# Kernel tuning notes

Measured on AMD Instinct MI355X. Metric: run time of the kernel, lower is better.

## Reference

```python
"""Two layers of a chunk-causal hybrid streaming-encoder trunk.

Each layer = (parallel-branch token-mixer sub-layer) then (squared-ReLU MLP sub-layer),
both with DeepNorm post-normalisation x <- LN(alpha*x + gate_c * sublayer(u)) and
adaLN conditioning (shift/scale/gate from the per-sequence vector c).
Token-mixer branches (all read the same modulated, normalised input u):
  A multi-scale causal pooling (windows 2/4/8/16, cumulative-sum form, minus token)
  B chunked attention over own chunk + 8 previous chunks with clipped relative bias
  C Conformer convolution module (GLU -> causal depthwise conv 31 -> LN -> swish)
Branches are projected to D_MODEL, merged with per-channel sigmoid gates, then one
output projection.
Inputs: x (BATCH, SEQ, D_MODEL), c (BATCH, D_MODEL), per-layer weights stacked on a
leading DEPTH axis. Output: (BATCH, SEQ, D_MODEL).
"""
import jax, jax.numpy as jnp
from jax import lax
import numpy as np

D_MODEL = 1024
BATCH = 8
SEQ = 4096
DEPTH = 2

CHUNK = 64
POOL_WINDOWS = (2, 4, 8, 16)
POOL_GROUP = 64
D_POOL = POOL_GROUP * len(POOL_WINDOWS)
N_HEADS = 8
HEAD_DIM = 64
D_ATTN = N_HEADS * HEAD_DIM
N_PREV_CHUNKS = 8
BAND = (N_PREV_CHUNKS + 1) * CHUNK
REL_CLIP = 128
N_REL = 2 * REL_CLIP + 1
D_CONV = 256
CONV_WIDTH = 31
D_FF = 4 * D_MODEL
N_BRANCH = 3
IN_SIZES = (D_POOL, D_ATTN, D_ATTN, D_ATTN, 2 * D_CONV, N_BRANCH * D_MODEL)
IN_SPLITS = tuple(int(v) for v in np.cumsum(IN_SIZES)[:-1])
D_IN = int(sum(IN_SIZES))
ALPHA = (2.0 * DEPTH) ** 0.25
BETA = (8.0 * DEPTH) ** -0.25
LN_EPS = 1e-5
NEG_INF = -1e30


def layer_norm(x, g=None, b=None):
    xf = x.astype(jnp.float32)
    mu = jnp.mean(xf, axis=-1, keepdims=True)
    var = jnp.mean(jnp.square(xf - mu), axis=-1, keepdims=True)
    y = (xf - mu) * lax.rsqrt(var + LN_EPS)
    if g is not None:
        y = y * g.astype(jnp.float32) + b.astype(jnp.float32)
    return y.astype(x.dtype)


def pool_mixer(a, w_pool, pool_scale):
    B, S, _ = a.shape
    t = jnp.arange(S)
    outs = []
    for gi, w in enumerate(POOL_WINDOWS):
        xg = a[..., gi * POOL_GROUP:(gi + 1) * POOL_GROUP].astype(jnp.float32)
        cs = jnp.cumsum(xg, axis=1)
        cs_lag = jnp.pad(cs, ((0, 0), (w, 0), (0, 0)))[:, :S]
        count = jnp.minimum(t + 1, w).astype(jnp.float32)[None, :, None]
        outs.append((cs - cs_lag) / count - xg)
    p = jnp.stack(outs, axis=2).astype(a.dtype)
    p = jnp.einsum('bsgc,gcd->bsgd', p, w_pool).reshape(B, S, D_POOL)
    return p * pool_scale


def chunk_attention(q, k, v, rel_bias):
    B, S, _ = q.shape
    nc = S // CHUNK
    q = q.reshape(B, nc, CHUNK, N_HEADS, HEAD_DIM) * (HEAD_DIM ** -0.5)
    pad = ((0, 0), (N_PREV_CHUNKS * CHUNK, 0), (0, 0))
    kc = jnp.pad(k, pad).reshape(B, nc + N_PREV_CHUNKS, CHUNK, N_HEADS, HEAD_DIM)
    vc = jnp.pad(v, pad).reshape(B, nc + N_PREV_CHUNKS, CHUNK, N_HEADS, HEAD_DIM)
    band_idx = jnp.arange(nc)[:, None] + jnp.arange(N_PREV_CHUNKS + 1)[None, :]
    kb = kc[:, band_idx].reshape(B, nc, BAND, N_HEADS, HEAD_DIM)
    vb = vc[:, band_idx].reshape(B, nc, BAND, N_HEADS, HEAD_DIM)
    s = jnp.einsum('bnqhd,bnkhd->bnhqk', q, kb).astype(jnp.float32)
    qi = jnp.arange(CHUNK)[:, None]
    kj = jnp.arange(BAND)[None, :]
    rel = jnp.clip(N_PREV_CHUNKS * CHUNK + qi - kj, -REL_CLIP, REL_CLIP) + REL_CLIP
    bias = rel_bias[:, rel].astype(jnp.float32)
    key_pos = jnp.arange(nc)[:, None] * CHUNK + kj - N_PREV_CHUNKS * CHUNK
    valid = (key_pos >= 0)[None, :, None, None, :]
    s = jnp.where(valid, s + bias[None, None], NEG_INF)
    p = jax.nn.softmax(s, axis=-1).astype(vb.dtype)
    o = jnp.einsum('bnhqk,bnkhd->bnqhd', p, vb)
    return o.reshape(B, S, D_ATTN)


def conv_module(cin, conv_w, conv_b, ln_g, ln_b):
    h = cin[..., :D_CONV] * jax.nn.sigmoid(cin[..., D_CONV:])
    h = jnp.pad(h, ((0, 0), (CONV_WIDTH - 1, 0), (0, 0)))
    h = lax.conv_general_dilated(h, conv_w[:, None, :].astype(h.dtype), window_strides=(1,),
                                 padding='VALID', dimension_numbers=('NWC', 'WIO', 'NWC'),
                                 feature_group_count=D_CONV) + conv_b
    return jax.nn.silu(layer_norm(h, ln_g, ln_b))


def setup_inputs(seed: int = 0) -> dict:
    key = jax.random.key(seed)
    ks = jax.random.split(key, 26)
    L, D = DEPTH, D_MODEL

    def nrm(k, shape, scale):
        return jax.random.normal(k, shape, jnp.float32) * scale

    return {
        'x': nrm(ks[0], (BATCH, SEQ, D), 1.0),
        'c': nrm(ks[1], (BATCH, D), 1.0),
        'w_ada': nrm(ks[2], (L, D, 6 * D), 0.5 * D ** -0.5),
        'b_ada': nrm(ks[3], (L, 6 * D), 0.02),
        'w_in': nrm(ks[4], (L, D, D_IN), D ** -0.5),
        'b_gate': nrm(ks[5], (L, N_BRANCH * D), 0.1),
        'w_pool': nrm(ks[6], (L, len(POOL_WINDOWS), POOL_GROUP, POOL_GROUP), POOL_GROUP ** -0.5),
        'pool_scale': 1.0 + nrm(ks[7], (L, D_POOL), 0.1),
        'rel_bias': nrm(ks[8], (L, N_HEADS, N_REL), 0.1),
        'conv_w': nrm(ks[9], (L, CONV_WIDTH, D_CONV), CONV_WIDTH ** -0.5),
        'conv_b': nrm(ks[10], (L, D_CONV), 0.02),
        'conv_ln_g': 1.0 + nrm(ks[11], (L, D_CONV), 0.05),
        'conv_ln_b': nrm(ks[12], (L, D_CONV), 0.02),
        'w_br_pool': nrm(ks[13], (L, D_POOL, D), BETA * D_POOL ** -0.5),
        'w_br_attn': nrm(ks[14], (L, D_ATTN, D), BETA * D_ATTN ** -0.5),
        'w_br_conv': nrm(ks[15], (L, D_CONV, D), BETA * D_CONV ** -0.5),
        'w_o': nrm(ks[16], (L, D, D), BETA * D ** -0.5),
        'ln_mix_g': 1.0 + nrm(ks[17], (L, D), 0.05),
        'ln_mix_b': nrm(ks[18], (L, D), 0.02),
        'w_ff1': nrm(ks[19], (L, D, D_FF), D ** -0.5),
        'b_ff1': nrm(ks[20], (L, D_FF), 0.02),
        'w_ff2': nrm(ks[21], (L, D_FF, D), BETA * D_FF ** -0.5),
        'b_ff2': nrm(ks[22], (L, D), 0.02),
        'ln_ff_g': 1.0 + nrm(ks[23], (L, D), 0.05),
        'ln_ff_b': nrm(ks[24], (L, D), 0.02),
    }


def reference(x, c, w_ada, b_ada, w_in, b_gate, w_pool, pool_scale, rel_bias, conv_w, conv_b,
              conv_ln_g, conv_ln_b, w_br_pool, w_br_attn, w_br_conv, w_o, ln_mix_g, ln_mix_b,
              w_ff1, b_ff1, w_ff2, b_ff2, ln_ff_g, ln_ff_b):
    B, S, _ = x.shape
    c_act = jax.nn.silu(c)
    for l in range(DEPTH):
        mod = (c_act @ w_ada[l] + b_ada[l])[:, None, :]
        sh_m, sc_m, g_m, sh_f, sc_f, g_f = jnp.split(mod, 6, axis=-1)

        u = layer_norm(x) * (1 + sc_m) + sh_m
        z = u @ w_in[l]
        z_pool, z_q, z_k, z_v, z_conv, z_gate = jnp.split(z, IN_SPLITS, axis=-1)
        y_pool = pool_mixer(z_pool, w_pool[l], pool_scale[l]) @ w_br_pool[l]
        y_attn = chunk_attention(z_q, z_k, z_v, rel_bias[l]) @ w_br_attn[l]
        y_conv = conv_module(z_conv, conv_w[l], conv_b[l], conv_ln_g[l], conv_ln_b[l]) @ w_br_conv[l]
        gates = jax.nn.sigmoid(z_gate + b_gate[l]).reshape(B, S, N_BRANCH, D_MODEL)
        merged = gates[:, :, 0] * y_pool + gates[:, :, 1] * y_attn + gates[:, :, 2] * y_conv
        mix_out = merged @ w_o[l]
        x = layer_norm(ALPHA * x + g_m * mix_out, ln_mix_g[l], ln_mix_b[l])

        u = layer_norm(x) * (1 + sc_f) + sh_f
        h = jnp.square(jax.nn.relu(u @ w_ff1[l] + b_ff1[l]))
        ff_out = h @ w_ff2[l] + b_ff2[l]
        x = layer_norm(ALPHA * x + g_f * ff_out, ln_ff_g[l], ln_ff_b[l])
    return x
```

## Files before the change

### kernel.hip

```cpp
#include <hip/hip_runtime.h>
#include <hip/hip_cooperative_groups.h>
#include <cstdio>
#include <cstdint>
namespace cg = cooperative_groups;

#ifndef MK_ONE_LAUNCH
#define MK_ONE_LAUNCH 1
#endif

#define LAS __attribute__((address_space(3)))
typedef unsigned short bf16_t;
typedef short bf16x8 __attribute__((ext_vector_type(8)));
typedef float f32x4 __attribute__((ext_vector_type(4)));
typedef float f32x16 __attribute__((ext_vector_type(16)));
typedef unsigned u32x4 __attribute__((ext_vector_type(4)));
typedef unsigned u32x2 __attribute__((ext_vector_type(2)));

constexpr int M = 32768, D = 1024, SEQ = 4096, DFF = 4096, DEPTH = 2;
constexpr int ZM_LD = 1792, ZG_LD = 3072;
constexpr int NWIN = 4864;
constexpr float ALPHA = 1.4142135623730951f;
constexpr float LN_EPS = 1e-5f;
constexpr float LOG2E = 1.4426950408889634f;
constexpr float QSCALE = 0.125f * LOG2E;

constexpr size_t MiB = 1u << 20;
constexpr size_t WS_MOD = 1 * MiB;
constexpr size_t WS_W = 2 * MiB, WS_WL = 31 * MiB;
constexpr size_t W_IN = 0, W_V = 9 * MiB + MiB / 2, W_BP = 10 * MiB + MiB / 2, W_BA = 11 * MiB, W_BC = 12 * MiB, W_O = 12 * MiB + MiB / 2, W_1 = 14 * MiB + MiB / 2, W_2 = 22 * MiB + MiB / 2;
constexpr size_t WS_UB = 64 * MiB;
constexpr size_t WS_ZM = 128 * MiB;
constexpr size_t WS_VT = 240 * MiB;
constexpr size_t WS_ZG = 272 * MiB;
constexpr size_t WS_H = 128 * MiB;
constexpr size_t WS_MG = 128 * MiB;
constexpr size_t WS_END = 464 * MiB;

constexpr int LDS_BYTES = 147456;
constexpr int NPH = 2 + 8 * DEPTH;

typedef float f32x2_t __attribute__((ext_vector_type(2))); typedef __bf16 bf16x2_t __attribute__((ext_vector_type(2)));
__device__ __forceinline__ unsigned cvt_pk_bf16(float lo, float hi) { f32x2_t v = {lo, hi}; bf16x2_t b = __builtin_convertvector(v, bf16x2_t); return __builtin_bit_cast(unsigned, b); }
__device__ __forceinline__ float bf_lo(unsigned u) { return __uint_as_float(u << 16); }
__device__ __forceinline__ float bf_hi(unsigned u) { return __uint_as_float(u & 0xffff0000u); }
__device__ __forceinline__ float sigmoid_f(float x) { return __builtin_amdgcn_rcpf(1.f + __builtin_amdgcn_exp2f(-LOG2E * x)); }
__device__ __forceinline__ unsigned f2bf(float f) { unsigned u = __builtin_bit_cast(unsigned, f); return (u + 0x7fffu + ((u >> 16) & 1u)) >> 16; }
__device__ __forceinline__ float wave_sum(float v) {
#pragma unroll
    for (int o = 1; o < 64; o <<= 1) v += __shfl_xor(v, o);
    return v;
}
#define LDS_WAIT() asm volatile("s_waitcnt lgkmcnt(0)" ::: "memory")

namespace pg8 {
constexpr int BM = 256, BK = 64, HALF = 128, HTB = HALF * BK * 2, STAGE_BYTES = 8 * HTB, NXCD = 8, WGM = 8;
__host__ __device__ __forceinline__ int lds_byte(int r, int c) { const int st = (r >> 4) * 2 + (c >> 5), rr = r & 15, cc = c & 31, ob = rr * 64 + cc * 2; return st * 1024 + (ob ^ (((ob >> 9) & 1) << 5)); }
__host__ __device__ __forceinline__ void stage_rc(int b, int& R, int& C) { const int st = b / 1024, sb = b % 1024, swz = sb ^ (((sb >> 9) & 1) << 5); R = (st >> 1) * 16 + swz / 64; C = (st & 1) * 32 + (swz % 64) / 2; }
__host__ __device__ __forceinline__ int perm32(int rho) { const int n = rho >> 4, i = rho & 15; return 8 * (i >> 2) + 4 * n + (i & 3); }

struct Unit { int pm, pn; };
struct Gemm { const bf16_t* A; const bf16_t* Bt; int M, N, K, lda, ldb; };

struct StaticOrder {
    int nM, nN, nwg, G, c;
    __host__ __device__ void init(int M_, int N_, int G_, int c_) { nM = M_ / BM; nN = N_ / BM; nwg = nM * nN; G = G_; c = c_; }
    __host__ __device__ bool next(int i, Unit& u) const {
        const long L = (long)i * G + c; if (L >= nwg) return false;
        int wgid = (int)L; { const int q = nwg / NXCD, r = nwg % NXCD, xcd = wgid % NXCD, off = wgid / NXCD; wgid = (xcd < r ? xcd * (q + 1) : r * (q + 1) + (xcd - r) * q) + off; }
        const int nig = WGM * nN, gid = wgid / nig, fm = gid * WGM, gsz = (nM - fm) < WGM ? (nM - fm) : WGM;
        u.pm = fm + ((wgid % nig) % gsz); u.pn = (wgid % nig) / gsz; return true;
    }
};

typedef f32x4 Acc[2][2][4][2];

template <class Epi>
__device__ __forceinline__ void gemm_phase(LAS unsigned char* lds, const int tid, const Gemm g, const StaticOrder& S, const Epi& E) {
    const int wid = __builtin_amdgcn_readfirstlane(tid >> 6), lane = tid & 63, wr = wid >> 2, wc = wid & 3, fr = lane & 15, fq = lane >> 4;
    const int K = g.K, nt = K / BK;
    unsigned voffA[2], voffB[2];
#pragma unroll
    for (int i = 0; i < 2; ++i) { int R, C; stage_rc(tid * 16 + i * 8192, R, C); const int Rb = Epi::PERM ? ((R & ~31) + perm32(R & 31)) : R;
        voffA[i] = (unsigned)(R * g.lda + C) * 2u; voffB[i] = (unsigned)(Rb * g.ldb + C) * 2u; }
    const size_t kstep = (size_t)(BK * 2);
    const size_t hA = (size_t)HALF * g.lda * 2, hB = (size_t)HALF * g.ldb * 2;
    const size_t tA = 2 * hA, tB = 2 * hB;
    const unsigned ldsw = (unsigned)wid * 1024u;
    const int aoff = lds_byte(wr * 64 + fr, fq * 8), boff = lds_byte(wc * 32 + fr, fq * 8);
#define PG8_SA(b, h) (((b) * 2 + (h)) * HTB)
#define PG8_SB(b, h) ((4 + (b) * 2 + (h)) * HTB)
#define PG8_STAGE(bufoff, gbase, voff) do { _Pragma("unroll") for (int _i = 0; _i < 2; ++_i) \
        __builtin_amdgcn_global_load_lds((const unsigned*)((const char*)(gbase) + (voff)[_i]), (LAS unsigned*)(lds + (bufoff) + ldsw + _i * 8192), 16, 0, 0); } while (0)
#define PG8_LDA(dst, b, h) do { _Pragma("unroll") for (int m = 0; m < 4; ++m) _Pragma("unroll") for (int k = 0; k < 2; ++k) dst[m][k] = *(const LAS bf16x8*)(lds + PG8_SA(b, h) + aoff + m * 2048 + k * 1024); } while (0)
#define PG8_LDB(dst, b, h) do { _Pragma("unroll") for (int n = 0; n < 2; ++n) _Pragma("unroll") for (int k = 0; k < 2; ++k) dst[n][k] = *(const LAS bf16x8*)(lds + PG8_SB(b, h) + boff + n * 2048 + k * 1024); } while (0)
#define PG8_MMA(ai, bj, At, Bt) do { __builtin_amdgcn_s_setprio(1); _Pragma("unroll") for (int m = 0; m < 4; ++m) _Pragma("unroll") for (int n = 0; n < 2; ++n) _Pragma("unroll") for (int k = 0; k < 2; ++k) \
        acc[ai][bj][m][n] = __builtin_amdgcn_mfma_f32_16x16x32_bf16(Bt[n][k], At[m][k], acc[ai][bj][m][n], 0, 0, 0); __builtin_amdgcn_s_setprio(0); } while (0)
#define PG8_WAIT_V(n) asm volatile("s_waitcnt vmcnt(" #n ")" ::: "memory")
#define PG8_WAIT_L(n) asm volatile("s_waitcnt lgkmcnt(" #n ")" ::: "memory")
#define PG8_BAR __builtin_amdgcn_s_barrier()
#define PG8_SCHED __builtin_amdgcn_sched_barrier(0)
    Unit cur, nxt; int ui = 0;
    if (!S.next(0, cur)) return;
    Acc acc;
#pragma unroll
    for (int a = 0; a < 2; ++a)
#pragma unroll
        for (int b = 0; b < 2; ++b)
#pragma unroll
            for (int m = 0; m < 4; ++m)
#pragma unroll
                for (int n = 0; n < 2; ++n) acc[a][b][m][n] = (f32x4){0.f, 0.f, 0.f, 0.f};
    bf16x8 At[4][2], B0[2][2], B1[2][2];
    const char* cA = (const char*)g.A + (size_t)cur.pm * tA; const char* cB = (const char*)g.Bt + (size_t)cur.pn * tB;
    PG8_STAGE(PG8_SB(0, 0), cB, voffB); PG8_STAGE(PG8_SB(0, 1), cB + hB, voffB); PG8_STAGE(PG8_SA(0, 0), cA, voffA); PG8_STAGE(PG8_SA(0, 1), cA + hA, voffA);
    if (wr == 1) PG8_BAR;
    PG8_WAIT_V(2); PG8_BAR;
    PG8_STAGE(PG8_SB(1, 0), cB + kstep, voffB); PG8_STAGE(PG8_SA(1, 0), cA + kstep, voffA); PG8_STAGE(PG8_SB(1, 1), cB + hB + kstep, voffB);
    PG8_WAIT_V(6); PG8_BAR;
    for (;;) {
        const bool has_next = S.next(ui + 1, nxt);
        const char* nA = has_next ? (const char*)g.A + (size_t)nxt.pm * tA : cA; const char* nB = has_next ? (const char*)g.Bt + (size_t)nxt.pn * tB : cB;
        for (int t = 0; t < nt; t += 2) {
            const bool last = (t == nt - 2);
            const char* a1 = cA + (size_t)(t + 1) * kstep;
            const char* a2 = last ? nA : cA + (size_t)(t + 2) * kstep; const char* b2 = last ? nB : cB + (size_t)(t + 2) * kstep;
            const char* a3 = a2 + kstep; const char* b3 = b2 + kstep;
            PG8_LDB(B0, 0, 0); PG8_LDB(B1, 0, 1); PG8_SCHED; PG8_LDA(At, 0, 0); PG8_STAGE(PG8_SA(1, 1), a1 + hA, voffA);
            PG8_WAIT_V(8); PG8_WAIT_L(0); PG8_BAR; PG8_MMA(0, 0, At, B0); PG8_MMA(0, 1, At, B1); PG8_BAR; PG8_SCHED;
            PG8_LDA(At, 0, 1); PG8_STAGE(PG8_SB(0, 0), b2, voffB); PG8_STAGE(PG8_SB(0, 1), b2 + hB, voffB); PG8_STAGE(PG8_SA(0, 0), a2, voffA);
            PG8_WAIT_V(8); PG8_WAIT_L(0); PG8_BAR; PG8_MMA(1, 0, At, B0); PG8_MMA(1, 1, At, B1); PG8_BAR; PG8_SCHED;
            PG8_LDB(B0, 1, 0); PG8_LDB(B1, 1, 1); PG8_SCHED; PG8_LDA(At, 1, 0); PG8_STAGE(PG8_SA(0, 1), a2 + hA, voffA);
            PG8_WAIT_V(8); PG8_WAIT_L(0); PG8_BAR; PG8_MMA(0, 0, At, B0); PG8_MMA(0, 1, At, B1); PG8_BAR; PG8_SCHED;
            PG8_LDA(At, 1, 1); PG8_STAGE(PG8_SB(1, 0), b3, voffB); PG8_STAGE(PG8_SB(1, 1), b3 + hB, voffB); PG8_STAGE(PG8_SA(1, 0), a3, voffA);
            PG8_WAIT_V(8); PG8_WAIT_L(0); PG8_BAR; PG8_MMA(1, 0, At, B0); PG8_MMA(1, 1, At, B1); PG8_BAR; PG8_SCHED;
        }
        if (wr == 0) PG8_BAR;
        E(acc, cur, wr, wc, fr, fq);
        if (!has_next) break;
#pragma unroll
        for (int a = 0; a < 2; ++a)
#pragma unroll
            for (int b = 0; b < 2; ++b)
#pragma unroll
                for (int m = 0; m < 4; ++m)
#pragma unroll
                    for (int n = 0; n < 2; ++n) acc[a][b][m][n] = (f32x4){0.f, 0.f, 0.f, 0.f};
        cur = nxt; cA = nA; cB = nB; ++ui;
        if (wr == 1) PG8_BAR;
    }
    PG8_WAIT_V(0);
    PG8_BAR;
#undef PG8_SA
#undef PG8_SB
#undef PG8_STAGE
#undef PG8_LDA
#undef PG8_LDB
#undef PG8_MMA
#undef PG8_WAIT_V
#undef PG8_WAIT_L
#undef PG8_BAR
#undef PG8_SCHED
}

struct EpiZ {
    static constexpr bool PERM = true;
    bf16_t* zm; bf16_t* zg; const float* bgate;
    __device__ __forceinline__ void operator()(const Acc& acc, const Unit& u, int wr, int wc, int fr, int fq) const {
        const int row0 = u.pm * BM + wr * 64 + fr;
        if (u.pn < 7) {
            const float sc = (u.pn == 1 || u.pn == 2) ? QSCALE : 1.f;
            const int col0 = u.pn * BM + wc * 32 + 8 * fq;
#pragma unroll
            for (int ai = 0; ai < 2; ++ai)
#pragma unroll
                for (int m = 0; m < 4; ++m) { bf16_t* rowp = zm + (size_t)(row0 + ai * HALF + m * 16) * ZM_LD + col0;
#pragma unroll
                    for (int bj = 0; bj < 2; ++bj) { const f32x4 v0 = acc[ai][bj][m][0] * sc, v1 = acc[ai][bj][m][1] * sc;
                        u32x4 w; w.x = cvt_pk_bf16(v0[0], v0[1]); w.y = cvt_pk_bf16(v0[2], v0[3]); w.z = cvt_pk_bf16(v1[0], v1[1]); w.w = cvt_pk_bf16(v1[2], v1[3]);
                        *(u32x4*)(rowp + bj * HALF) = w; } }
        } else {
            const int col0 = (u.pn - 7) * BM + wc * 32 + 8 * fq;
            f32x4 bv[2][2];
#pragma unroll
            for (int bj = 0; bj < 2; ++bj)
#pragma unroll
                for (int n = 0; n < 2; ++n) bv[bj][n] = *(const f32x4*)(bgate + col0 + bj * HALF + 4 * n);
#pragma unroll
            for (int ai = 0; ai < 2; ++ai)
#pragma unroll
                for (int m = 0; m < 4; ++m) { bf16_t* rowp = zg + (size_t)(row0 + ai * HALF + m * 16) * ZG_LD + col0;
#pragma unroll
                    for (int bj = 0; bj < 2; ++bj) { f32x4 v0 = acc[ai][bj][m][0] + bv[bj][0], v1 = acc[ai][bj][m][1] + bv[bj][1];
#pragma unroll
                        for (int e = 0; e < 4; ++e) { v0[e] = sigmoid_f(v0[e]); v1[e] = sigmoid_f(v1[e]); }
                        u32x4 w; w.x = cvt_pk_bf16(v0[0], v0[1]); w.y = cvt_pk_bf16(v0[2], v0[3]); w.z = cvt_pk_bf16(v1[0], v1[1]); w.w = cvt_pk_bf16(v1[2], v1[3]);
                        *(u32x4*)(rowp + bj * HALF) = w; } }
        }
    }
};
template <int ACT> struct EpiBf16 {
    static constexpr bool PERM = true;
    bf16_t* O; int ldc; const float* bias;
    __device__ __forceinline__ void operator()(const Acc& acc, const Unit& u, int wr, int wc, int fr, int fq) const {
        const int row0 = u.pm * BM + wr * 64 + fr, col0 = u.pn * BM + wc * 32 + 8 * fq;
        f32x4 bv[2][2];
#pragma unroll
        for (int bj = 0; bj < 2; ++bj)
#pragma unroll
            for (int n = 0; n < 2; ++n) bv[bj][n] = ACT ? *(const f32x4*)(bias + col0 + bj * HALF + 4 * n) : (f32x4){0.f, 0.f, 0.f, 0.f};
#pragma unroll
        for (int ai = 0; ai < 2; ++ai)
#pragma unroll
            for (int m = 0; m < 4; ++m) { bf16_t* rowp = O + (size_t)(row0 + ai * HALF + m * 16) * ldc + col0;
#pragma unroll
                for (int bj = 0; bj < 2; ++bj) { f32x4 v0 = acc[ai][bj][m][0] + bv[bj][0], v1 = acc[ai][bj][m][1] + bv[bj][1];
                    if (ACT) {
#pragma unroll
                        for (int e = 0; e < 4; ++e) { const float a = fmaxf(v0[e], 0.f), b = fmaxf(v1[e], 0.f); v0[e] = a * a; v1[e] = b * b; } }
                    u32x4 w; w.x = cvt_pk_bf16(v0[0], v0[1]); w.y = cvt_pk_bf16(v0[2], v0[3]); w.z = cvt_pk_bf16(v1[0], v1[1]); w.w = cvt_pk_bf16(v1[2], v1[3]);
                    *(u32x4*)(rowp + bj * HALF) = w; } }
    }
};
struct EpiGate {
    static constexpr bool PERM = true;
    bf16_t* mg; const bf16_t* zg; int first;
    __device__ __forceinline__ void operator()(const Acc& acc, const Unit& u, int wr, int wc, int fr, int fq) const {
        const int row0 = u.pm * BM + wr * 64 + fr, col0 = u.pn * BM + wc * 32 + 8 * fq;
#pragma unroll
        for (int ai = 0; ai < 2; ++ai)
#pragma unroll
            for (int m = 0; m < 4; ++m) { const size_t r = (size_t)(row0 + ai * HALF + m * 16);
#pragma unroll
                for (int bj = 0; bj < 2; ++bj) {
                    const u32x4 gv = *(const u32x4*)(zg + r * ZG_LD + col0 + bj * HALF);
                    bf16_t* mp = mg + r * D + col0 + bj * HALF;
                    u32x4 ov = (u32x4){0u, 0u, 0u, 0u}; if (!first) ov = *(const u32x4*)mp;
                    const f32x4 a0 = acc[ai][bj][m][0], a1 = acc[ai][bj][m][1];
                    u32x4 w;
                    w.x = cvt_pk_bf16(bf_lo(ov.x) + bf_lo(gv.x) * a0[0], bf_hi(ov.x) + bf_hi(gv.x) * a0[1]);
                    w.y = cvt_pk_bf16(bf_lo(ov.y) + bf_lo(gv.y) * a0[2], bf_hi(ov.y) + bf_hi(gv.y) * a0[3]);
                    w.z = cvt_pk_bf16(bf_lo(ov.z) + bf_lo(gv.z) * a1[0], bf_hi(ov.z) + bf_hi(gv.z) * a1[1]);
                    w.w = cvt_pk_bf16(bf_lo(ov.w) + bf_lo(gv.w) * a1[2], bf_hi(ov.w) + bf_hi(gv.w) * a1[3]);
                    *(u32x4*)mp = w; } }
    }
};
struct EpiRes {
    static constexpr bool PERM = false;
    const float* xin; float* out; const float* gvec; const float* bias;
    __device__ __forceinline__ void operator()(const Acc& acc, const Unit& u, int wr, int wc, int fr, int fq) const {
        const int row0 = u.pm * BM + wr * 64 + fr, col0 = u.pn * BM + wc * 32 + 4 * fq;
        const float* gp = gvec + (size_t)(u.pm >> 4) * 6144;
#pragma unroll
        for (int bj = 0; bj < 2; ++bj)
#pragma unroll
            for (int n = 0; n < 2; ++n) { const int col = col0 + bj * HALF + n * 16;
                const f32x4 gv = *(const f32x4*)(gp + col); const f32x4 bv = bias ? *(const f32x4*)(bias + col) : (f32x4){0.f, 0.f, 0.f, 0.f};
#pragma unroll
                for (int ai = 0; ai < 2; ++ai)
#pragma unroll
                    for (int m = 0; m < 4; ++m) { const size_t off = (size_t)(row0 + ai * HALF + m * 16) * D + col;
                        const f32x4 xv = *(const f32x4*)(xin + off);
                        *(f32x4*)(out + off) = xv * ALPHA + gv * (acc[ai][bj][m][n] + bv); } }
    }
};
}

struct Args { const float* in[25]; float* out; unsigned char* ws; int ph_lo, ph_hi; };
enum { I_X = 0, I_C, I_WADA, I_BADA, I_WIN, I_BGATE, I_WPOOL, I_PSCALE, I_RELB, I_CONVW, I_CONVB, I_CLNG, I_CLNB, I_WBP, I_WBA, I_WBC, I_WO, I_LMG, I_LMB, I_W1, I_B1, I_W2, I_B2, I_LFG, I_LFB };

__device__ __forceinline__ void tr_item(const float* W, int N, int k0, int n0, bf16_t* dst, int dK, LAS float* scr, int lane) {
    float tv[32];
#pragma unroll
    for (int i = 0; i < 32; ++i) tv[i] = W[(size_t)(k0 + 2 * i + (lane >> 5)) * N + n0 + (lane & 31)];
#pragma unroll
    for (int i = 0; i < 32; ++i) scr[(2 * i + (lane >> 5)) * 33 + (lane & 31)] = tv[i];
    LDS_WAIT();
    const int c = lane & 7;
#pragma unroll
    for (int j = 0; j < 4; ++j) { const int n = (lane >> 3) + 8 * j; const LAS float* s = scr + (8 * c) * 33 + n;
        u32x4 o; o.x = f2bf(s[0 * 33]) | (f2bf(s[1 * 33]) << 16); o.y = f2bf(s[2 * 33]) | (f2bf(s[3 * 33]) << 16); o.z = f2bf(s[4 * 33]) | (f2bf(s[5 * 33]) << 16); o.w = f2bf(s[6 * 33]) | (f2bf(s[7 * 33]) << 16);
        *(u32x4*)(dst + (size_t)n * dK + 8 * c) = o; }
    LDS_WAIT();
}

template <int MODE>
__device__ __forceinline__ void ln_pass(const float* src, float* dst, bf16_t* u, const float* g, const float* bb, const float* modsc, const float* modsh, int gw, int ngw, int lane) {
    for (int row0 = gw * 16; row0 < M; row0 += ngw * 16) {
        const int batch = row0 >> 12;
        f32x4 gv[4], bv[4], scv[4], shv[4];
#pragma unroll
        for (int j = 0; j < 4; ++j) {
            if (MODE >= 1) { gv[j] = *(const f32x4*)(g + 4 * lane + 256 * j); bv[j] = *(const f32x4*)(bb + 4 * lane + 256 * j); }
            if (MODE != 2) { scv[j] = *(const f32x4*)(modsc + (size_t)batch * 6144 + 4 * lane + 256 * j) + 1.f; shv[j] = *(const f32x4*)(modsh + (size_t)batch * 6144 + 4 * lane + 256 * j); }
        }
        f32x4 nv[4], nw[4];
#pragma unroll
        for (int j = 0; j < 4; ++j) { nv[j] = *(const f32x4*)(src + (size_t)row0 * D + 4 * lane + 256 * j); nw[j] = *(const f32x4*)(src + (size_t)(row0 + 1) * D + 4 * lane + 256 * j); }
        for (int r = 0; r < 16; ++r) {
            const size_t off = (size_t)(row0 + r) * D + 4 * lane;
            f32x4 v[4];
#pragma unroll
            for (int j = 0; j < 4; ++j) { v[j] = nv[j]; nv[j] = nw[j]; }
            if (r < 14) {
#pragma unroll
                for (int j = 0; j < 4; ++j) nw[j] = *(const f32x4*)(src + off + 2 * D + 256 * j);
            }
            float s = 0.f;
#pragma unroll
            for (int j = 0; j < 4; ++j) s += (v[j].x + v[j].y) + (v[j].z + v[j].w);
            float mean = wave_sum(s) * (1.f / D), s2 = 0.f;
#pragma unroll
            for (int j = 0; j < 4; ++j) { v[j] = v[j] - mean; s2 += (v[j].x * v[j].x + v[j].y * v[j].y) + (v[j].z * v[j].z + v[j].w * v[j].w); }
            float rstd = 1.f / sqrtf(wave_sum(s2) * (1.f / D) + LN_EPS);
            if (MODE >= 1) {
                s = 0.f;
#pragma unroll
                for (int j = 0; j < 4; ++j) { v[j] = v[j] * rstd * gv[j] + bv[j]; *(f32x4*)(dst + off + 256 * j) = v[j]; s += (v[j].x + v[j].y) + (v[j].z + v[j].w); }
                if (MODE == 1) {
                    mean = wave_sum(s) * (1.f / D); s2 = 0.f;
#pragma unroll
                    for (int j = 0; j < 4; ++j) { v[j] = v[j] - mean; s2 += (v[j].x * v[j].x + v[j].y * v[j].y) + (v[j].z * v[j].z + v[j].w * v[j].w); }
                    rstd = 1.f / sqrtf(wave_sum(s2) * (1.f / D) + LN_EPS);
                }
            }
            if (MODE != 2) {
#pragma unroll
                for (int j = 0; j < 4; ++j) { const f32x4 o = v[j] * rstd * scv[j] + shv[j]; u32x2 w; w.x = cvt_pk_bf16(o.x, o.y); w.y = cvt_pk_bf16(o.z, o.w); *(u32x2*)(u + off + 256 * j) = w; }
            }
        }
    }
}

__device__ __forceinline__ void attn_wave(const bf16_t* zm, const bf16_t* vt, bf16_t* bcat, const LAS float* rb  , int b, int n, int h, int qh, int lane) {
    const int r32 = lane & 31, hi = lane >> 5;
    const size_t tok0 = (size_t)b * SEQ + (size_t)n * 64;
    const bf16_t* qp = zm + (tok0 + qh * 32 + r32) * ZM_LD + 256 + h * 64 + hi * 8;
    bf16x8 qf[4];
#pragma unroll
    for (int d0 = 0; d0 < 4; ++d0) qf[d0] = *(const bf16x8*)(qp + d0 * 16);
    const int pi = (r32 & ~12) | ((r32 & 4) << 1) | ((r32 & 8) >> 1);
    float m_run = -1e30f, l_run = 0.f;
    f32x16 o[2];
#pragma unroll
    for (int r = 0; r < 16; ++r) { o[0][r] = 0.f; o[1][r] = 0.f; }
    const int qi = qh * 32 + r32;
    const int jlo = n < 8 ? 8 - n : 0;
    bf16x8 kf[2][4];
    {   const size_t kt0 = tok0 - (size_t)(8 - jlo) * 64;
#pragma unroll
        for (int kb = 0; kb < 2; ++kb) { const bf16_t* kp = zm + (kt0 + kb * 32 + pi) * ZM_LD + 768 + h * 64 + hi * 8;
#pragma unroll
            for (int d0 = 0; d0 < 4; ++d0) kf[kb][d0] = *(const bf16x8*)(kp + d0 * 16); } }
    for (int j = jlo; j <= 8; ++j) {
        const int delta = 8 - j;
        const size_t kt0 = tok0 - (size_t)delta * 64;
        bf16x8 vf[2][4], kn[2][4];
#pragma unroll
        for (int db = 0; db < 2; ++db) { const bf16_t* vp = vt + (size_t)(h * 64 + db * 32 + r32) * M + kt0 + hi * 8;
#pragma unroll
            for (int c = 0; c < 4; ++c) vf[db][c] = *(const bf16x8*)(vp + c * 16); }
        {   const size_t kt1 = kt0 + (j < 8 ? 64 : 0);
#pragma unroll
            for (int kb = 0; kb < 2; ++kb) { const bf16_t* kp = zm + (kt1 + kb * 32 + pi) * ZM_LD + 768 + h * 64 + hi * 8;
#pragma unroll
                for (int d0 = 0; d0 < 4; ++d0) kn[kb][d0] = *(const bf16x8*)(kp + d0 * 16); } }
        f32x16 s[2];
#pragma unroll
        for (int kb = 0; kb < 2; ++kb) {
#pragma unroll
            for (int r = 0; r < 16; ++r) s[kb][r] = 0.f;
#pragma unroll
            for (int d0 = 0; d0 < 4; ++d0) s[kb] = __builtin_amdgcn_mfma_f32_32x32x16_bf16(kf[kb][d0], qf[d0], s[kb], 0, 0, 0);
        }
        if (delta >= 3) {
            const float cb = rb[256];
#pragma unroll
            for (int kb = 0; kb < 2; ++kb)
#pragma unroll
                for (int r = 0; r < 16; ++r) s[kb][r] += cb;
        } else {
            const int base = delta * 64 + qi - 8 * hi;
#pragma unroll
            for (int kb = 0; kb < 2; ++kb)
#pragma unroll
                for (int r = 0; r < 16; ++r) { int dd = base - (kb * 32 + 16 * (r >> 3) + (r & 7)); dd = dd > 128 ? 128 : dd; s[kb][r] += rb[dd + 128]; }
        }
        float mx = s[0][0];
#pragma unroll
        for (int kb = 0; kb < 2; ++kb)
#pragma unroll
            for (int r = 0; r < 16; ++r) mx = fmaxf(mx, s[kb][r]);
        mx = fmaxf(mx, __shfl_xor(mx, 32));
        const float m_new = fmaxf(m_run, mx);
        const float f = __builtin_amdgcn_exp2f(m_run - m_new);
        m_run = m_new;
        float ps = 0.f;
#pragma unroll
        for (int kb = 0; kb < 2; ++kb)
#pragma unroll
            for (int r = 0; r < 16; ++r) { s[kb][r] = __builtin_amdgcn_exp2f(s[kb][r] - m_new); ps += s[kb][r]; }
        l_run = l_run * f + ps;
#pragma unroll
        for (int r = 0; r < 16; ++r) { o[0][r] *= f; o[1][r] *= f; }
        bf16x8 pf[4];
#pragma unroll
        for (int c = 0; c < 4; ++c) { const int kb = c >> 1, s8 = (c & 1) * 8; u32x4 w;
            w.x = cvt_pk_bf16(s[kb][s8 + 0], s[kb][s8 + 1]); w.y = cvt_pk_bf16(s[kb][s8 + 2], s[kb][s8 + 3]); w.z = cvt_pk_bf16(s[kb][s8 + 4], s[kb][s8 + 5]); w.w = cvt_pk_bf16(s[kb][s8 + 6], s[kb][s8 + 7]);
            pf[c] = __builtin_bit_cast(bf16x8, w); }
#pragma unroll
        for (int db = 0; db < 2; ++db)
#pragma unroll
            for (int c = 0; c < 4; ++c) o[db] = __builtin_amdgcn_mfma_f32_32x32x16_bf16(vf[db][c], pf[c], o[db], 0, 0, 0);
#pragma unroll
        for (int kb = 0; kb < 2; ++kb)
#pragma unroll
            for (int d0 = 0; d0 < 4; ++d0) kf[kb][d0] = kn[kb][d0];
    }
    const float l = l_run + __shfl_xor(l_run, 32);
    const float inv = 1.f / l;
// ... 26 lines not shown
#define ATT_DMA_K(kt) do { _Pragma("unroll") for (int _i = 0; _i < 8; ++_i) __builtin_amdgcn_global_load_lds((const unsigned*)(ksrc + ((kt) + (size_t)(((_i & 1) << 2) + (((_i >> 1) & 1) << 4) + ((_i >> 2) << 5))) * ZM_LD), (LAS unsigned*)(wl + _i * 1024), 16, 0, 0); } while (0)
#define ATT_DMA_V(kt) do { _Pragma("unroll") for (int _i = 0; _i < 8; ++_i) __builtin_amdgcn_global_load_lds((const unsigned*)(vsrc + (size_t)(8 * _i) * M + (kt)), (LAS unsigned*)(wl + 8192 + _i * 1024), 16, 0, 0); } while (0)
    { const size_t kt0 = tok0 - (size_t)(8 - jlo) * 64; ATT_DMA_K(kt0); ATT_DMA_V(kt0); }
    for (int j = jlo; j <= 8; ++j) {
        const int delta = 8 - j; const bool last = (j == 8);
        const size_t kt0 = tok0 - (size_t)delta * 64;
        asm volatile("s_waitcnt vmcnt(8)" ::: "memory");
        bf16x8 pf[2][4];
#pragma unroll
        for (int qh = 0; qh < 2; ++qh) {
            f32x16 s[2];
#pragma unroll
            for (int kb = 0; kb < 2; ++kb) {
#pragma unroll
                for (int r = 0; r < 16; ++r) s[kb][r] = 0.f;
#pragma unroll
                for (int d0 = 0; d0 < 4; ++d0) { const bf16x8 kfr = *(const LAS bf16x8*)(wl + kb * 4096 + kfo + (((2 * d0 + hi) ^ sw) * 16));
                    s[kb] = __builtin_amdgcn_mfma_f32_32x32x16_bf16(kfr, qf[qh][d0], s[kb], 0, 0, 0); }
            }
            if (qh == 1 && !last) { asm volatile("s_waitcnt lgkmcnt(0)" ::: "memory"); ATT_DMA_K(kt0 + 64); }
            const int qi = qh * 32 + r32;
            if (delta >= 3) {
                const float cb = rb[256];
#pragma unroll
                for (int kb = 0; kb < 2; ++kb)
#pragma unroll
                    for (int r = 0; r < 16; ++r) s[kb][r] += cb;
            } else {
                const int base = delta * 64 + qi - 8 * hi;
#pragma unroll
                for (int kb = 0; kb < 2; ++kb)
#pragma unroll
                    for (int r = 0; r < 16; ++r) { int dd = base - (kb * 32 + 16 * (r >> 3) + (r & 7)); dd = dd > 128 ? 128 : dd; s[kb][r] += rb[dd + 128]; }
            }
            float mx = s[0][0];
#pragma unroll
            for (int kb = 0; kb < 2; ++kb)
#pragma unroll
                for (int r = 0; r < 16; ++r) mx = fmaxf(mx, s[kb][r]);
            mx = fmaxf(mx, __shfl_xor(mx, 32));
            const float m_new = fmaxf(m_run[qh], mx);
            const float f = __builtin_amdgcn_exp2f(m_run[qh] - m_new);
            m_run[qh] = m_new;
            float ps = 0.f;
#pragma unroll
            for (int kb = 0; kb < 2; ++kb)
#pragma unroll
                for (int r = 0; r < 16; ++r) { s[kb][r] = __builtin_amdgcn_exp2f(s[kb][r] - m_new); ps += s[kb][r]; }
            l_run[qh] = l_run[qh] * f + ps;
#pragma unroll
            for (int r = 0; r < 16; ++r) { o[qh][0][r] *= f; o[qh][1][r] *= f; }
#pragma unroll
            for (int c = 0; c < 4; ++c) { const int kb = c >> 1, s8 = (c & 1) * 8; u32x4 w;
                w.x = cvt_pk_bf16(s[kb][s8 + 0], s[kb][s8 + 1]); w.y = cvt_pk_bf16(s[kb][s8 + 2], s[kb][s8 + 3]); w.z = cvt_pk_bf16(s[kb][s8 + 4], s[kb][s8 + 5]); w.w = cvt_pk_bf16(s[kb][s8 + 6], s[kb][s8 + 7]);
                pf[qh][c] = __builtin_bit_cast(bf16x8, w); }
        }
        if (!last) asm volatile("s_waitcnt vmcnt(8)" ::: "memory"); else asm volatile("s_waitcnt vmcnt(0)" ::: "memory");
#pragma unroll
        for (int db = 0; db < 2; ++db)
#pragma unroll
            for (int c = 0; c < 4; ++c) { const bf16x8 vfr = *(const LAS bf16x8*)(wl + 8192 + db * 4096 + kfo + (((2 * c + hi) ^ sw) * 16));
                o[0][db] = __builtin_amdgcn_mfma_f32_32x32x16_bf16(vfr, pf[0][c], o[0][db], 0, 0, 0);
                o[1][db] = __builtin_amdgcn_mfma_f32_32x32x16_bf16(vfr, pf[1][c], o[1][db], 0, 0, 0); }
        if (!last) { asm volatile("s_waitcnt lgkmcnt(0)" ::: "memory"); ATT_DMA_V(kt0 + 64); }
    }
#undef ATT_DMA_K
#undef ATT_DMA_V
#pragma unroll
    for (int qh = 0; qh < 2; ++qh) {
        const float l = l_run[qh] + __shfl_xor(l_run[qh], 32);
        const float inv = 1.f / l;
        bf16_t* op = bcat + (tok0 + qh * 32 + r32) * D + 256 + h * 64 + 4 * hi;
#pragma unroll
        for (int db = 0; db < 2; ++db)
#pragma unroll
            for (int g4 = 0; g4 < 4; ++g4) { u32x2 w; w.x = cvt_pk_bf16(o[qh][db][4 * g4 + 0] * inv, o[qh][db][4 * g4 + 1] * inv); w.y = cvt_pk_bf16(o[qh][db][4 * g4 + 2] * inv, o[qh][db][4 * g4 + 3] * inv);
                *(u32x2*)(op + db * 32 + 8 * g4) = w; }
    }
}

template <int W>
__device__ __forceinline__ void pool_item(const bf16_t* zm, bf16_t* ub, int r, int c0) {
    const int t = r & (SEQ - 1), cnt = (t + 1) < W ? (t + 1) : W;
    const bf16_t* p = zm + (size_t)r * ZM_LD + c0;
    u32x4 v[W];
#pragma unroll
    for (int i = 0; i < W; ++i) { v[i] = (u32x4){0u, 0u, 0u, 0u}; if (i < cnt) v[i] = *(const u32x4*)(p - (size_t)i * ZM_LD); }
    float s[8];
#pragma unroll
    for (int e = 0; e < 8; ++e) s[e] = 0.f;
#pragma unroll
    for (int i = 0; i < W; ++i) { s[0] += bf_lo(v[i].x); s[1] += bf_hi(v[i].x); s[2] += bf_lo(v[i].y); s[3] += bf_hi(v[i].y); s[4] += bf_lo(v[i].z); s[5] += bf_hi(v[i].z); s[6] += bf_lo(v[i].w); s[7] += bf_hi(v[i].w); }
    const float inv = 1.f / (float)cnt;
    u32x4 o; o.x = cvt_pk_bf16(s[0] * inv - bf_lo(v[0].x), s[1] * inv - bf_hi(v[0].x)); o.y = cvt_pk_bf16(s[2] * inv - bf_lo(v[0].y), s[3] * inv - bf_hi(v[0].y));
    o.z = cvt_pk_bf16(s[4] * inv - bf_lo(v[0].z), s[5] * inv - bf_hi(v[0].z)); o.w = cvt_pk_bf16(s[6] * inv - bf_lo(v[0].w), s[7] * inv - bf_hi(v[0].w));
    *(u32x4*)(ub + (size_t)r * D + c0) = o;
}

__device__ __forceinline__ void conv_unit(LAS unsigned char* lds, const bf16_t* zm, bf16_t* bcat, const float* cw, const float* cb, const float* lg, const float* lb, int unit, int tid, int wave, int lane) {
    LAS float* hbuf = (LAS float*)(lds + 16384);
    LAS float* obuf = (LAS float*)(lds + 16384 + 62 * 256 * 4);
    const int b = unit >> 7, t0 = (unit & 127) * 32;
    for (int it = tid; it < 62 * 32; it += 512) {
        const int i = it >> 5, c8 = (it & 31) * 8, t = t0 - 30 + i;
        f32x4 h0 = (f32x4){0.f, 0.f, 0.f, 0.f}, h1 = h0;
        if (t >= 0) {
            const bf16_t* p = zm + ((size_t)b * SEQ + t) * ZM_LD + 1280 + c8;
            const u32x4 av = *(const u32x4*)p, gv = *(const u32x4*)(p + 256);
            h0 = (f32x4){bf_lo(av.x) * sigmoid_f(bf_lo(gv.x)), bf_hi(av.x) * sigmoid_f(bf_hi(gv.x)), bf_lo(av.y) * sigmoid_f(bf_lo(gv.y)), bf_hi(av.y) * sigmoid_f(bf_hi(gv.y))};
            h1 = (f32x4){bf_lo(av.z) * sigmoid_f(bf_lo(gv.z)), bf_hi(av.z) * sigmoid_f(bf_hi(gv.z)), bf_lo(av.w) * sigmoid_f(bf_lo(gv.w)), bf_hi(av.w) * sigmoid_f(bf_hi(gv.w))};
        }
        *(LAS f32x4*)(hbuf + i * 256 + c8) = h0; *(LAS f32x4*)(hbuf + i * 256 + c8 + 4) = h1;
    }
    __syncthreads();
    {
        const int c = tid & 255, th = tid >> 8;
        float w[31];
#pragma unroll
        for (int j = 0; j < 31; ++j) w[j] = cw[j * 256 + c];
        float acc[16]; const float bias = cb[c];
#pragma unroll
        for (int tt = 0; tt < 16; ++tt) acc[tt] = bias;
#pragma unroll
        for (int i = 0; i < 46; ++i) { const float hv = hbuf[(th * 16 + i) * 256 + c];
#pragma unroll
            for (int tt = 0; tt < 16; ++tt) { if (i - tt >= 0 && i - tt <= 30) acc[tt] += hv * w[i - tt]; } }
#pragma unroll
        for (int tt = 0; tt < 16; ++tt) obuf[(th * 16 + tt) * 256 + c] = acc[tt];
    }
    __syncthreads();
    {
        const f32x4 g4 = *(const f32x4*)(lg + 4 * lane), b4 = *(const f32x4*)(lb + 4 * lane);
#pragma unroll
        for (int k = 0; k < 4; ++k) { const int tok = wave * 4 + k;
            f32x4 v = *(const LAS f32x4*)(obuf + tok * 256 + 4 * lane);
            const float mean = wave_sum((v.x + v.y) + (v.z + v.w)) * (1.f / 256.f);
            v = v - mean;
            const float var = wave_sum((v.x * v.x + v.y * v.y) + (v.z * v.z + v.w * v.w)) * (1.f / 256.f);
            const float rstd = 1.f / sqrtf(var + LN_EPS);
            f32x4 y = v * rstd * g4 + b4;
#pragma unroll
            for (int e = 0; e < 4; ++e) y[e] = y[e] * sigmoid_f(y[e]);
            u32x2 wv; wv.x = cvt_pk_bf16(y.x, y.y); wv.y = cvt_pk_bf16(y.z, y.w);
            *(u32x2*)(bcat + ((size_t)b * SEQ + t0 + tok) * D + 768 + 4 * lane) = wv; }
    }
    __syncthreads();
}

__global__ void __launch_bounds__(512, 2) fwd(Args a) {
    extern __shared__ __attribute__((aligned(16))) unsigned char lds_raw[];
    LAS unsigned char* lds = (LAS unsigned char*)lds_raw;
    cg::grid_group grid = cg::this_grid();
    const int ph_lo = a.ph_lo, ph_hi = a.ph_hi;

    for (int ph = ph_lo; ph < ph_hi; ++ph) {
        if (ph > ph_lo) grid.sync();
        const __attribute__((address_space(4))) Args* ap = (const __attribute__((address_space(4))) Args*)__builtin_amdgcn_kernarg_segment_ptr();
        asm volatile("" : "+s"(ap));
        int tid = threadIdx.x; asm volatile("" : "+v"(tid));
        const int lane = tid & 63, wave = __builtin_amdgcn_readfirstlane(tid >> 6);
        const int G = gridDim.x, bx = blockIdx.x;
        const int vcu = (G % 8 == 0) ? (bx % 8) * (G / 8) + bx / 8 : bx;
        const int gw = vcu * 8 + wave, ngw = G * 8;
#define AIN(k) (ap->in[k])
        unsigned char* ws = ap->ws;
        float* mod = (float*)(ws + WS_MOD);
        bf16_t* UB = (bf16_t*)(ws + WS_UB); bf16_t* ZM = (bf16_t*)(ws + WS_ZM); bf16_t* VT = (bf16_t*)(ws + WS_VT); bf16_t* ZG = (bf16_t*)(ws + WS_ZG);
        bf16_t* HB = (bf16_t*)(ws + WS_H); bf16_t* MG = (bf16_t*)(ws + WS_MG);
        float* outp = ap->out;
        if (ph == 0) {
            LAS float* cact = (LAS float*)(lds + 98304);
            for (int i = tid; i < 8 * D; i += 512) { const float cv = AIN(I_C)[i]; cact[i] = cv * sigmoid_f(cv); }
            __syncthreads();
            LAS float* part = (LAS float*)(lds + 131072);
            for (int it = bx; it < 192; it += G) {
                const int l = it / 96, j = (it % 96) * 64 + lane;
                const float* W = AIN(I_WADA) + (size_t)l * D * 6144 + (size_t)(wave * 128) * 6144 + j;
                float acc[8];
#pragma unroll
                for (int b = 0; b < 8; ++b) acc[b] = 0.f;
                for (int k = 0; k < 128; k += 16) {
                    float wv[16];
#pragma unroll
                    for (int u = 0; u < 16; ++u) wv[u] = W[(size_t)(k + u) * 6144];
#pragma unroll
                    for (int b = 0; b < 8; ++b) {
#pragma unroll
                        for (int q = 0; q < 4; ++q) { const f32x4 c0 = *(const LAS f32x4*)(cact + b * D + wave * 128 + k + 4 * q);
                            acc[b] += (c0.x * wv[4 * q] + c0.y * wv[4 * q + 1]) + (c0.z * wv[4 * q + 2] + c0.w * wv[4 * q + 3]); } }
                }
#pragma unroll
                for (int b = 0; b < 8; ++b) part[(wave * 8 + b) * 64 + lane] = acc[b];
                __syncthreads();
                { float s = AIN(I_BADA)[l * 6144 + j];
#pragma unroll
                  for (int w = 0; w < 8; ++w) s += part[(w * 8 + wave) * 64 + lane];
                  mod[(size_t)(l * 8 + wave) * 6144 + j] = s; }
                __syncthreads();
            }
            LAS float* scr = (LAS float*)(lds + wave * 8704);
            constexpr int PER_L = 7680 + 128;
            for (int it = gw; it < DEPTH * PER_L; it += ngw) {
                const int l = it / PER_L; int r = it % PER_L;
                unsigned char* wl = ws + WS_W + (size_t)l * WS_WL;
                if (r < 2688) { const int k0 = (r / 168) * 64, n0 = (r % 168) * 32;
                    bf16_t* dst = (n0 >= 1280 && n0 < 1792) ? (bf16_t*)(wl + W_V) + (size_t)(n0 - 1280) * D + k0 : (bf16_t*)(wl + W_IN) + (size_t)(n0 >= 1792 ? n0 - 512 : n0) * D + k0;
                    tr_item(AIN(I_WIN) + (size_t)l * D * 5376, 5376, k0, n0, dst, D, scr, lane); continue; } r -= 2688;
                if (r < 256) { const int k0 = (r / 32) * 64, n0 = (r % 32) * 32; tr_item(AIN(I_WBA) + (size_t)l * 512 * D, D, k0, n0, (bf16_t*)(wl + W_BA) + (size_t)n0 * 512 + k0, 512, scr, lane); continue; } r -= 256;
                if (r < 128) { const int k0 = (r / 32) * 64, n0 = (r % 32) * 32; tr_item(AIN(I_WBC) + (size_t)l * 256 * D, D, k0, n0, (bf16_t*)(wl + W_BC) + (size_t)n0 * 256 + k0, 256, scr, lane); continue; } r -= 128;
                if (r < 512) { const int k0 = (r / 32) * 64, n0 = (r % 32) * 32; tr_item(AIN(I_WO) + (size_t)l * D * D, D, k0, n0, (bf16_t*)(wl + W_O) + (size_t)n0 * D + k0, D, scr, lane); continue; } r -= 512;
                if (r < 2048) { const int k0 = (r / 128) * 64, n0 = (r % 128) * 32; tr_item(AIN(I_W1) + (size_t)l * D * DFF, DFF, k0, n0, (bf16_t*)(wl + W_1) + (size_t)n0 * D + k0, D, scr, lane); continue; } r -= 2048;
                if (r < 2048) { const int k0 = (r / 32) * 64, n0 = (r % 32) * 32; tr_item(AIN(I_W2) + (size_t)l * DFF * D, D, k0, n0, (bf16_t*)(wl + W_2) + (size_t)n0 * DFF + k0, DFF, scr, lane); continue; } r -= 2048;
                {
                    const int g = r >> 5, n0 = (r & 31) * 32;
                    const float* ps = AIN(I_PSCALE) + l * 256 + g * 64; const float* wb = AIN(I_WBP) + (size_t)l * 256 * D + (size_t)(g * 64) * D + n0;
#pragma unroll 8
                    for (int i = 0; i < 32; ++i) { const int d = 2 * i + (lane >> 5), n = lane & 31; scr[n * 68 + d] = ps[d] * wb[(size_t)d * D + n]; }
                    LDS_WAIT();
                    f32x4 wpr[16]; const float* wp = AIN(I_WPOOL) + ((size_t)(l * 4 + g) * 64 + lane) * 64;
#pragma unroll
                    for (int q = 0; q < 16; ++q) wpr[q] = *(const f32x4*)(wp + 4 * q);
                    bf16_t* dst = (bf16_t*)(wl + W_BP) + (size_t)n0 * 256 + g * 64 + lane;
                    for (int n = 0; n < 32; ++n) { float acc = 0.f;
#pragma unroll
                        for (int q = 0; q < 16; ++q) { const f32x4 sv = *(const LAS f32x4*)(scr + n * 68 + 4 * q); acc += (wpr[q].x * sv.x + wpr[q].y * sv.y) + (wpr[q].z * sv.z + wpr[q].w * sv.w); }
                        dst[(size_t)n * 256] = (bf16_t)f2bf(acc); }
                    LDS_WAIT();
                }
            }
            __syncthreads();
        } else if (ph == 1) {
            ln_pass<0>(AIN(I_X), nullptr, UB, nullptr, nullptr, mod + 1 * D, mod + 0 * D, gw, ngw, lane);
        } else {
            const int l = (ph - 2) >> 3, sp = (ph - 2) & 7;
            unsigned char* wl = ws + WS_W + (size_t)l * WS_WL;
            const float* modl = mod + (size_t)l * 8 * 6144;
            if (sp == 0) {
                { pg8::Gemm g{UB, (const bf16_t*)(wl + W_IN), M, NWIN, D, D, D}; pg8::StaticOrder S; S.init(M, NWIN, G, bx);
                  pg8::EpiZ E{ZM, ZG, AIN(I_BGATE) + l * 3072};
                  pg8::gemm_phase(lds, tid, g, S, E); }
                { pg8::Gemm g{(const bf16_t*)(wl + W_V), UB, 512, M, D, D, D}; pg8::StaticOrder S; S.init(512, M, G, bx);
                  pg8::EpiBf16<0> E{VT, M, nullptr};
                  pg8::gemm_phase(lds, tid, g, S, E); }
            } else if (sp == 1) {
                LAS float* rbl = (LAS float*)lds;
                for (int i = tid; i < 8 * 257; i += 512) { const int h = i / 257, k = i % 257; rbl[h * 264 + k] = AIN(I_RELB)[(size_t)l * 8 * 257 + i] * LOG2E; }
                __syncthreads();
                for (int unit = vcu; unit < 512; unit += G) { const int b = unit >> 6, n = unit & 63;
                    attn_wave2(ZM, VT, UB, rbl + wave * 264, lds + 16384 + wave * 16384, b, n, wave, lane); }
                for (int it = gw; it < (M / 8) * 4; it += ngw) {
                    const int gi = it & 3, r = (it >> 2) * 8 + (lane >> 3), c0 = gi * 64 + (lane & 7) * 8;
                    if (gi == 0) pool_item<2>(ZM, UB, r, c0); else if (gi == 1) pool_item<4>(ZM, UB, r, c0); else if (gi == 2) pool_item<8>(ZM, UB, r, c0); else pool_item<16>(ZM, UB, r, c0);
                }
                __syncthreads();
                for (int unit = vcu; unit < 1024; unit += G)
                    conv_unit(lds, ZM, UB, AIN(I_CONVW) + l * 31 * 256, AIN(I_CONVB) + l * 256, AIN(I_CLNG) + l * 256, AIN(I_CLNB) + l * 256, unit, tid, wave, lane);
            } else if (sp == 2) {
                for (int br = 0; br < 3; ++br) {
                    const int K = br == 1 ? 512 : 256, aoff = br == 0 ? 0 : (br == 1 ? 256 : 768);
                    const bf16_t* Bt = (const bf16_t*)(wl + (br == 0 ? W_BP : (br == 1 ? W_BA : W_BC)));
                    pg8::Gemm g{UB + aoff, Bt, M, D, K, D, K}; pg8::StaticOrder S; S.init(M, D, G, bx);
                    pg8::EpiGate E{MG, ZG + br * D, br == 0};
                    pg8::gemm_phase(lds, tid, g, S, E);
                }
            } else if (sp == 3 || sp == 6) {
                const bool ff = (sp == 6);
                pg8::Gemm g{ff ? HB : MG, (const bf16_t*)(wl + (ff ? W_2 : W_O)), M, D, ff ? DFF : D, ff ? DFF : D, ff ? DFF : D}; pg8::StaticOrder S; S.init(M, D, G, bx);
                pg8::EpiRes E{(!ff && l == 0) ? AIN(I_X) : outp, outp, modl + (ff ? 5 : 2) * D, ff ? AIN(I_B2) + l * D : nullptr};
                pg8::gemm_phase(lds, tid, g, S, E);
            } else if (sp == 4) {
                ln_pass<1>(outp, outp, UB, AIN(I_LMG) + l * D, AIN(I_LMB) + l * D, modl + 4 * D, modl + 3 * D, gw, ngw, lane);
            } else if (sp == 5) {
                pg8::Gemm g{UB, (const bf16_t*)(wl + W_1), M, DFF, D, D, D}; pg8::StaticOrder S; S.init(M, DFF, G, bx);
                pg8::EpiBf16<1> E{HB, DFF, AIN(I_B1) + l * DFF};
                pg8::gemm_phase(lds, tid, g, S, E);
            } else {
                if (l + 1 < DEPTH) ln_pass<1>(outp, outp, UB, AIN(I_LFG) + l * D, AIN(I_LFB) + l * D, modl + 8 * 6144 + 1 * D, modl + 8 * 6144 + 0 * D, gw, ngw, lane);
                else ln_pass<2>(outp, outp, nullptr, AIN(I_LFG) + l * D, AIN(I_LFB) + l * D, nullptr, nullptr, gw, ngw, lane);
            }
        }
    }
}

extern "C" void kernel_launch(void* const* d_in, const int* in_sizes, int n_in, void* d_out, int out_size, void* d_ws, size_t ws_size, hipStream_t stream) {
    static int grid = 0;
    if (grid == 0) {
        if (n_in != 25 || in_sizes[0] != M * D || out_size != M * D || ws_size < WS_END) {
            fprintf(stderr, "kernel_launch: unexpected shapes: n_in %d in0 %d out %d ws %zu (need %zu); nothing launched\n", n_in, n_in > 0 ? in_sizes[0] : -1, out_size, ws_size, (size_t)WS_END); grid = -1; return; }
        int dev = 0, cus = 0, per_cu = 0;
        if (hipGetDevice(&dev) != hipSuccess || hipDeviceGetAttribute(&cus, hipDeviceAttributeMultiprocessorCount, dev) != hipSuccess) { grid = -1; return; }
        if (hipFuncSetAttribute((const void*)fwd, hipFuncAttributeMaxDynamicSharedMemorySize, LDS_BYTES) != hipSuccess) { fprintf(stderr, "kernel_launch: hipFuncSetAttribute failed\n"); grid = -1; return; }
        if (hipOccupancyMaxActiveBlocksPerMultiprocessor(&per_cu, (const void*)fwd, 512, LDS_BYTES) != hipSuccess || per_cu < 1) { fprintf(stderr, "kernel_launch: occupancy query says %d blocks per CU\n", per_cu); (void)hipGetLastError(); grid = -1; return; }
        grid = cus;
    }
    if (grid < 0) return;
    Args a{};
    for (int i = 0; i < 25; ++i) a.in[i] = (const float*)d_in[i];
    a.out = (float*)d_out; a.ws = (unsigned char*)d_ws;
#if MK_ONE_LAUNCH
    a.ph_lo = 0; a.ph_hi = NPH;
    void* args[] = {&a};
    hipError_t e = hipLaunchCooperativeKernel((const void*)fwd, dim3(grid), dim3(512), args, LDS_BYTES, stream);
    if (e != hipSuccess) fprintf(stderr, "cooperative launch failed: %s (grid %d)\n", hipGetErrorString(e), grid);
#else
    for (int ph = 0; ph < NPH; ++ph) { a.ph_lo = ph; a.ph_hi = ph + 1; hipLaunchKernelGGL(fwd, dim3(grid), dim3(512), LDS_BYTES, stream, a); }
#endif
}
```

Baseline: 3.254 ms.

## Replace cooperative grid.sync with hierarchical per-XCD atomic barrier

Replaces most cooperative-groups grid syncs between phases with a two-level barrier: blocks first arrive on a per-XCD counter, then one representative per XCD joins a top-level counter. The first sync stays a grid.sync and is used to register each block's XCD. The aim is to cut global atomic contention and cross-die traffic at each phase boundary. It adds spin timeouts, extra LDS state, and a phase loop that is now fully unrolled, which risks code bloat and subtle memory-ordering bugs.

```diff
diff --git a/kernel.hip b/kernel.hip
--- a/kernel.hip
+++ b/kernel.hip
@@ -36,7 +36,8 @@
 constexpr size_t WS_MG = 128 * MiB;
 constexpr size_t WS_END = 464 * MiB;
 
-constexpr int LDS_BYTES = 147456;
+constexpr int LDS_BYTES = 147456 + 256;
+constexpr size_t WS_BAR = 65536;
 constexpr int NPH = 2 + 8 * DEPTH;
 
 typedef float f32x2_t __attribute__((ext_vector_type(2))); typedef __bf16 bf16x2_t __attribute__((ext_vector_type(2)));
@@ -265,6 +266,76 @@
 };
 }
 
+
+#define RLX_AGENT __ATOMIC_RELAXED, __HIP_MEMORY_SCOPE_AGENT
+#define XB_TMO      128
+#define XB_XCNT(j)  (256  + 64 * (j))
+#define XB_XSUB(j)  (1280 + 64 * (j))
+#define XB_XGEN(j)  (2304 + 64 * (j))
+#define XB_TOP      3328
+#define XB_TOPGEN   3392
+#define XCD_BAR_WORDS 3456
+#define XB_SPIN_CAP (1u << 18)
+
+__device__ __forceinline__ unsigned xb_ld(unsigned* p)              { return __hip_atomic_load(p, __ATOMIC_RELAXED, __HIP_MEMORY_SCOPE_AGENT); }
+__device__ __forceinline__ unsigned xb_add(unsigned* p, unsigned v) { return __hip_atomic_fetch_add(p, v, __ATOMIC_RELAXED, __HIP_MEMORY_SCOPE_AGENT); }
+__device__ __forceinline__ unsigned xb_xcc_id() { return (unsigned)__builtin_amdgcn_s_getreg((3 << 11) | 20) & 0xFu; }
+#define XB_SPIN(cond, bar) do { unsigned _sp = 0; while (cond) { __builtin_amdgcn_s_sleep(1); \
+    if ((++_sp & 255u) == 0u) { if (xb_ld(&(bar)[XB_TMO])) break; if (_sp > XB_SPIN_CAP) { atomicAdd(&(bar)[XB_TMO], 1u); break; } } } } while (0)
+
+struct XcdBarrier {
+    unsigned* bar; unsigned x;
+    volatile LAS unsigned* st;
+};
+
+__device__ __forceinline__ XcdBarrier xcd_barrier_post(unsigned* bar, volatile LAS unsigned* st) {
+    XcdBarrier b; b.bar = bar; b.x = xb_xcc_id(); b.st = st;
+    if (threadIdx.x == 0) (void)xb_add(&bar[XB_XCNT(b.x)], 1u);
+    return b;
+}
+__device__ __forceinline__ void xcd_barrier_complete(unsigned* bar, unsigned x, unsigned& nloc, unsigned& nx) {
+    const unsigned G = gridDim.x * gridDim.y * gridDim.z;
+    unsigned sum, cnt, mine, sp = 0u;
+    for (;;) {
+        sum = 0u; cnt = 0u; mine = 0u;
+#pragma unroll
+        for (unsigned j = 0; j < 16; ++j) { const unsigned c = xb_ld(&bar[XB_XCNT(j)]); sum += c; cnt += (c > 0u) ? 1u : 0u; mine = (j == x) ? c : mine; }
+        if (sum == G) break;
+        __builtin_amdgcn_s_sleep(1);
+        if ((++sp & 255u) == 0u) { if (xb_ld(&bar[XB_TMO])) break; if (sp > XB_SPIN_CAP) { atomicAdd(&bar[XB_TMO], 1u); break; } }
+    }
+    nloc = mine > 0u ? mine : 1u; nx = cnt > 0u ? cnt : 1u;
+}
+
+__device__ __forceinline__ void xcd_barrier(const XcdBarrier& b) {
+    asm volatile("s_waitcnt vmcnt(0)" ::: "memory");
+    __syncthreads();
+    if (threadIdx.x == 0) {
+        unsigned* bar = b.bar;
+        __builtin_amdgcn_s_waitcnt(0);
+        unsigned nloc = b.st[0], nx = b.st[1];
+        if (nloc == 0u) { xcd_barrier_complete(bar, b.x, nloc, nx); b.st[0] = nloc; b.st[1] = nx; }
+        const unsigned old = xb_add(&bar[XB_XSUB(b.x)], 1u);
+        const unsigned gen = old / nloc;
+        if (old + 1u == (gen + 1u) * nloc) {
+            __builtin_amdgcn_fence(__ATOMIC_RELEASE, "agent");
+            asm volatile("s_waitcnt vmcnt(0)" ::: "memory");
+            const unsigned og = xb_add(&bar[XB_TOP], 1u);
+            const unsigned tg = og / nx;
+            if (og + 1u == (tg + 1u) * nx) xb_add(&bar[XB_TOPGEN], 1u);
+            else XB_SPIN(xb_ld(&bar[XB_TOPGEN]) == tg, bar);
+            __builtin_amdgcn_fence(__ATOMIC_ACQUIRE, "agent");
+            xb_add(&bar[XB_XGEN(b.x)], 1u);
+            asm volatile("s_waitcnt vmcnt(0)" ::: "memory");
+        } else {
+            XB_SPIN(xb_ld(&bar[XB_XGEN(b.x)]) == gen, bar);
+            __builtin_amdgcn_fence(__ATOMIC_ACQUIRE, "agent");
+            asm volatile("s_waitcnt vmcnt(0)" ::: "memory");
+        }
+    }
+    __syncthreads();
+}
+
 struct Args { const float* in[25]; float* out; unsigned char* ws; int ph_lo, ph_hi; };
 enum { I_X = 0, I_C, I_WADA, I_BADA, I_WIN, I_BGATE, I_WPOOL, I_PSCALE, I_RELB, I_CONVW, I_CONVB, I_CLNG, I_CLNB, I_WBP, I_WBA, I_WBC, I_WO, I_LMG, I_LMB, I_W1, I_B1, I_W2, I_B2, I_LFG, I_LFB };
 
@@ -597,9 +668,15 @@
     LAS unsigned char* lds = (LAS unsigned char*)lds_raw;
     cg::grid_group grid = cg::this_grid();
     const int ph_lo = a.ph_lo, ph_hi = a.ph_hi;
-
-    for (int ph = ph_lo; ph < ph_hi; ++ph) {
-        if (ph > ph_lo) grid.sync();
+    {
+        if (threadIdx.x < 2) ((LAS unsigned*)(lds + 147456))[threadIdx.x] = 0u;
+        if (blockIdx.x == 0) for (int i = threadIdx.x; i < XCD_BAR_WORDS; i += 512) ((unsigned*)(a.ws + WS_BAR))[i] = 0u;
+        __syncthreads();
+    }
+
+#pragma clang loop unroll(full)
+    for (int ph = 0; ph < NPH; ++ph) {
+        if (ph < ph_lo || ph >= ph_hi) continue;
         const __attribute__((address_space(4))) Args* ap = (const __attribute__((address_space(4))) Args*)__builtin_amdgcn_kernarg_segment_ptr();
         asm volatile("" : "+s"(ap));
         int tid = threadIdx.x; asm volatile("" : "+v"(tid));
@@ -613,6 +690,11 @@
         bf16_t* UB = (bf16_t*)(ws + WS_UB); bf16_t* ZM = (bf16_t*)(ws + WS_ZM); bf16_t* VT = (bf16_t*)(ws + WS_VT); bf16_t* ZG = (bf16_t*)(ws + WS_ZG);
         bf16_t* HB = (bf16_t*)(ws + WS_H); bf16_t* MG = (bf16_t*)(ws + WS_MG);
         float* outp = ap->out;
+        if (ph > ph_lo) {
+            XcdBarrier B; B.bar = (unsigned*)(ws + WS_BAR); B.x = xb_xcc_id(); B.st = (volatile LAS unsigned*)(lds + 147456);
+            if (ph == ph_lo + 1) { grid.sync(); if (tid == 0) (void)xb_add(&B.bar[XB_XCNT(B.x)], 1u); }
+            else xcd_barrier(B);
+        }
         if (ph == 0) {
             LAS float* cact = (LAS float*)(lds + 98304);
             for (int i = tid; i < 8 * D; i += 512) { const float cv = AIN(I_C)[i]; cact[i] = cv * sigmoid_f(cv); }
```

Measured after the change: 2.865 ms. 12.0% less time.
